# Optimization experiments

Hardware: AMD Instinct MI355X
Metric: run time of the kernel (lower is better)

## Reference

```python
import jax, jax.numpy as jnp
from jax import lax
import numpy as np

D_MODEL = 1024
BATCH = 16
SEQ = 2048
DEPTH = 1

LRU_WIDTH = 512
LRU_HEADS = 8
LRU_BLOCK = LRU_WIDTH // LRU_HEADS
CONV_WIDTH = 4
LRU_C = 8.0
NSA_Q_HEADS = 8
NSA_KV_HEADS = 2
NSA_GROUP = NSA_Q_HEADS // NSA_KV_HEADS
HEAD_DIM = 64
NSA_WIDTH = NSA_Q_HEADS * HEAD_DIM
KV_WIDTH = NSA_KV_HEADS * HEAD_DIM
CMP_BLOCK = 32
CMP_STRIDE = 16
CMP_HIDDEN = 256
SLC_BLOCK = 64
SLC_TOP_N = 16
N_LOCAL_BLOCKS = 2
WINDOW = 512
WIN_QBLOCK = 128
SLC_QCHUNK = 32
ROPE_THETA = 10000.0
MIX_WIDTH = LRU_WIDTH + NSA_WIDTH
IN_SPLIT_SIZES = (LRU_WIDTH, LRU_WIDTH, NSA_WIDTH, KV_WIDTH, KV_WIDTH, KV_WIDTH, KV_WIDTH,
                  KV_WIDTH, KV_WIDTH, 3 * NSA_Q_HEADS)
IN_COLS = sum(IN_SPLIT_SIZES)
D_FF = 2816
ALPHA = (2.0 * DEPTH) ** 0.25
BETA = (8.0 * DEPTH) ** -0.25
LN_EPS = 1e-5
RMS_EPS = 1e-6
NEG = -1e30


def layer_norm(x, g, b):
    xf = x.astype(jnp.float32)
    mu = jnp.mean(xf, -1, keepdims=True)
    var = jnp.mean(jnp.square(xf - mu), -1, keepdims=True)
    return ((xf - mu) * lax.rsqrt(var + LN_EPS) * g + b).astype(x.dtype)


def rms_norm(x, g):
    xf = x.astype(jnp.float32)
    y = xf * lax.rsqrt(jnp.mean(xf * xf, -1, keepdims=True) + RMS_EPS)
    return (y * g).astype(x.dtype)


def swiglu_ffn(x, w_in, w_out):
    gate, up = jnp.split(x @ w_in, 2, axis=-1)
    return (jax.nn.silu(gate) * up) @ w_out


def rope(x):
    S = x.shape[1]
    half = HEAD_DIM // 2
    inv = ROPE_THETA ** (-jnp.arange(half, dtype=jnp.float32) / half)
    ang = jnp.arange(S, dtype=jnp.float32)[:, None] * inv[None, :]
    cos = jnp.cos(ang)[None, :, None, :]
    sin = jnp.sin(ang)[None, :, None, :]
    x1 = x[..., :half].astype(jnp.float32)
    x2 = x[..., half:].astype(jnp.float32)
    out = jnp.concatenate([x1 * cos - x2 * sin, x2 * cos + x1 * sin], axis=-1)
    return out.astype(x.dtype)


def causal_conv(x, w, b):
    S = x.shape[1]
    xp = jnp.pad(x, ((0, 0), (CONV_WIDTH - 1, 0), (0, 0)))
    y = b
    for j in range(CONV_WIDTH):
        y = y + xp[:, j:j + S] * w[j]
    return y


def rg_lru(x, w_a, b_a, w_x, b_x, lam):
    B, S, C = x.shape
    xh = x.reshape(B, S, LRU_HEADS, LRU_BLOCK)
    r = jax.nn.sigmoid(jnp.einsum('bshi,hij->bshj', xh, w_a) + b_a).reshape(B, S, C)
    i = jax.nn.sigmoid(jnp.einsum('bshi,hij->bshj', xh, w_x) + b_x).reshape(B, S, C)
    log_a = -LRU_C * r.astype(jnp.float32) * jax.nn.softplus(-lam.astype(jnp.float32))
    a = jnp.exp(log_a)
    mult = jnp.sqrt(-jnp.expm1(2.0 * log_a))
    mult = jnp.where(jnp.arange(S)[None, :, None] == 0, 1.0, mult)
    u = mult * (i * x).astype(jnp.float32)

    def combine(c1, c2):
        a1, b1 = c1
        a2, b2 = c2
        return a1 * a2, a2 * b1 + b2

    _, h = lax.associative_scan(combine, (a, u), axis=1)
    return h.astype(x.dtype)


def compress_blocks(k, pe, w1, w2):
    B, S, G, D = k.shape
    n_seg = S // CMP_STRIDE
    r = CMP_BLOCK // CMP_STRIDE
    n_cmp = n_seg - r + 1
    seg = k.reshape(B, n_seg, CMP_STRIDE, G, D)
    blocks = jnp.concatenate([seg[:, j:j + n_cmp] for j in range(r)], axis=2)
    blocks = blocks + pe[:, None, :]
    flat = blocks.transpose(0, 3, 1, 2, 4).reshape(B, G, n_cmp, CMP_BLOCK * D)
    return jax.nn.silu(flat @ w1) @ w2


def cmp_to_slc_overlap(n_cmp, n_blk):
    cs = np.arange(n_cmp) * CMP_STRIDE
    ce = cs + CMP_BLOCK - 1
    ss = np.arange(n_blk) * SLC_BLOCK
    se = ss + SLC_BLOCK - 1
    return ((cs[:, None] <= se[None, :]) & (ce[:, None] >= ss[None, :])).astype(np.float32)


def nsa_attention(q, k_cmp, v_cmp, k_slc, v_slc, k_win, v_win, gate_logits,
                  cmp_pe_k, cmp_w1_k, cmp_w2_k, cmp_pe_v, cmp_w1_v, cmp_w2_v):
    B, S = q.shape[0], q.shape[1]
    G, R, D = NSA_KV_HEADS, NSA_GROUP, HEAD_DIM
    scale = HEAD_DIM ** -0.5
    t = jnp.arange(S)
    qg = q.reshape(B, S, G, R, D).transpose(0, 2, 3, 1, 4)

    kc = compress_blocks(k_cmp, cmp_pe_k, cmp_w1_k, cmp_w2_k)
    vc = compress_blocks(v_cmp, cmp_pe_v, cmp_w1_v, cmp_w2_v)
    n_cmp = kc.shape[2]
    cmp_end = jnp.arange(n_cmp) * CMP_STRIDE + CMP_BLOCK - 1
    cmp_mask = cmp_end[None, :] <= t[:, None]
    s_cmp = jnp.einsum('bgrsd,bgnd->bgrsn', qg, kc).astype(jnp.float32) * scale
    p_cmp = jax.nn.softmax(jnp.where(cmp_mask, s_cmp, NEG), axis=-1)
    p_cmp = p_cmp * cmp_mask.any(-1)[:, None]
    o_cmp = jnp.einsum('bgrsn,bgnd->bgrsd', p_cmp.astype(vc.dtype), vc)

    n_blk = S // SLC_BLOCK
    overlap = jnp.asarray(cmp_to_slc_overlap(n_cmp, n_blk))
    imp = jnp.einsum('bgrsn,nj->bgsj', p_cmp, overlap)
    j = jnp.arange(n_blk)
    blk_valid = (j * SLC_BLOCK)[None, :] <= t[:, None]
    back = (t // SLC_BLOCK)[:, None] - j[None, :]
    forced = (j[None, :] == 0) | ((back >= 0) & (back < N_LOCAL_BLOCKS))
    score = jnp.where(blk_valid, jnp.where(forced, jnp.inf, imp), -jnp.inf)
    n_sel = min(SLC_TOP_N, n_blk)
    top_val, top_idx = lax.top_k(score, n_sel)
    sel_valid = top_val > -jnp.inf

    kb = k_slc.transpose(0, 2, 1, 3).reshape(B, G, n_blk, SLC_BLOCK, D)
    vb = v_slc.transpose(0, 2, 1, 3).reshape(B, G, n_blk, SLC_BLOCK, D)
    n_chunk = S // SLC_QCHUNK
    n_keys = n_sel * SLC_BLOCK
    q_ch = jnp.moveaxis(qg.reshape(B, G, R, n_chunk, SLC_QCHUNK, D), 3, 0)
    i_ch = jnp.moveaxis(top_idx.reshape(B, G, n_chunk, SLC_QCHUNK, n_sel), 2, 0)
    m_ch = jnp.moveaxis(sel_valid.reshape(B, G, n_chunk, SLC_QCHUNK, n_sel), 2, 0)
    starts = jnp.arange(n_chunk) * SLC_QCHUNK
    b_ix = jnp.arange(B)[:, None, None, None]
    g_ix = jnp.arange(G)[None, :, None, None]
    offs = jnp.arange(SLC_BLOCK)

    def sel_chunk(args):
        qc, ic, mc, c0 = args
        kg = kb[b_ix, g_ix, ic].reshape(B, G, SLC_QCHUNK, n_keys, D)
        vg = vb[b_ix, g_ix, ic].reshape(B, G, SLC_QCHUNK, n_keys, D)
        kpos = (ic[..., None] * SLC_BLOCK + offs).reshape(B, G, SLC_QCHUNK, n_keys)
        kval = jnp.broadcast_to(mc[..., None], mc.shape + (SLC_BLOCK,)).reshape(B, G, SLC_QCHUNK, n_keys)
        tq = c0 + jnp.arange(SLC_QCHUNK)
        mask = kval & (kpos <= tq[None, None, :, None])
        s = jnp.einsum('bgrtd,bgtkd->bgrtk', qc, kg).astype(jnp.float32) * scale
        p = jax.nn.softmax(jnp.where(mask[:, :, None], s, NEG), axis=-1)
        return jnp.einsum('bgrtk,bgtkd->bgrtd', p.astype(vg.dtype), vg)

    o_slc = lax.map(sel_chunk, (q_ch, i_ch, m_ch, starts))
    o_slc = jnp.moveaxis(o_slc, 0, 3).reshape(B, G, R, S, D)

    span = WINDOW + WIN_QBLOCK
    n_wb = S // WIN_QBLOCK
    pad = ((0, 0), (0, 0), (WINDOW, 0), (0, 0))
    kw = jnp.pad(k_win.transpose(0, 2, 1, 3), pad)
    vw = jnp.pad(v_win.transpose(0, 2, 1, 3), pad)
    q_wb = jnp.moveaxis(qg.reshape(B, G, R, n_wb, WIN_QBLOCK, D), 3, 0)

    def win_block(args):
        qb, i = args
        s0 = i * WIN_QBLOCK
        kk = lax.dynamic_slice_in_dim(kw, s0, span, axis=2)
        vv = lax.dynamic_slice_in_dim(vw, s0, span, axis=2)
        tq = s0 + jnp.arange(WIN_QBLOCK)
        kp = s0 - WINDOW + jnp.arange(span)
        diff = tq[:, None] - kp[None, :]
        mask = (diff >= 0) & (diff < WINDOW) & (kp >= 0)[None, :]
        s = jnp.einsum('bgrtd,bgkd->bgrtk', qb, kk).astype(jnp.float32) * scale
        p = jax.nn.softmax(jnp.where(mask, s, NEG), axis=-1)
        return jnp.einsum('bgrtk,bgkd->bgrtd', p.astype(vv.dtype), vv)

    o_win = lax.map(win_block, (q_wb, jnp.arange(n_wb)))
    o_win = jnp.moveaxis(o_win, 0, 3).reshape(B, G, R, S, D)

    g = jax.nn.sigmoid(gate_logits.reshape(B, S, G, R, 3).transpose(0, 2, 3, 1, 4))
    o = g[..., 0:1] * o_cmp + g[..., 1:2] * o_slc + g[..., 2:3] * o_win
    return o.transpose(0, 3, 1, 2, 4).reshape(B, S, NSA_WIDTH)


def hybrid_mixer(x, w_in, conv_w, conv_b, lru_w_a, lru_b_a, lru_w_x, lru_b_x, lru_lam,
                 cmp_pe_k, cmp_w1_k, cmp_w2_k, cmp_pe_v, cmp_w1_v, cmp_w2_v,
                 gn_lru, gn_nsa, w_out):
    B, S, _ = x.shape
    proj = x @ w_in
    cuts = np.cumsum(IN_SPLIT_SIZES)[:-1].tolist()
    (lru_x, lru_gate, q, k_cmp, v_cmp, k_slc, v_slc, k_win, v_win,
     gate_logits) = jnp.split(proj, cuts, axis=-1)

    h = rg_lru(causal_conv(lru_x, conv_w, conv_b), lru_w_a, lru_b_a, lru_w_x, lru_b_x, lru_lam)
    y_lru = h * jax.nn.gelu(lru_gate)

    def heads(a, n):
        return a.reshape(B, S, n, HEAD_DIM)
    y_nsa = nsa_attention(rope(heads(q, NSA_Q_HEADS)),
                          rope(heads(k_cmp, NSA_KV_HEADS)), heads(v_cmp, NSA_KV_HEADS),
                          rope(heads(k_slc, NSA_KV_HEADS)), heads(v_slc, NSA_KV_HEADS),
                          rope(heads(k_win, NSA_KV_HEADS)), heads(v_win, NSA_KV_HEADS),
                          gate_logits, cmp_pe_k, cmp_w1_k, cmp_w2_k, cmp_pe_v, cmp_w1_v, cmp_w2_v)

    y = jnp.concatenate([rms_norm(y_lru, gn_lru), rms_norm(y_nsa, gn_nsa)], axis=-1)
    return y @ w_out


def setup_inputs(seed: int = 0) -> dict:
    key = jax.random.key(seed)
    ks = jax.random.split(key, 32)
    f32 = jnp.float32
    L = DEPTH

    def nrm(k, shape, scale):
        return jax.random.normal(k, shape, f32) * scale

    u = jax.random.uniform(ks[12], (L, LRU_WIDTH), f32, 0.9, 0.999)
# ... rest of the reference not shown
```

## Files before the change

kernel.hip:

```cpp
#include <hip/hip_runtime.h>
#include <hip/hip_cooperative_groups.h>
#include <cstdio>
#include <cstdint>
namespace cg = cooperative_groups;

#define LAS __attribute__((address_space(3)))
typedef unsigned short bf16_t;
typedef short bf16x8 __attribute__((ext_vector_type(8)));
typedef short s16x4 __attribute__((ext_vector_type(4)));
typedef float f32x4 __attribute__((ext_vector_type(4)));
typedef float f32x16 __attribute__((ext_vector_type(16)));
typedef unsigned u32x4 __attribute__((ext_vector_type(4)));
typedef unsigned u32x2 __attribute__((ext_vector_type(2)));
typedef float f32x2_t __attribute__((ext_vector_type(2)));
typedef __bf16 bf16x2_t __attribute__((ext_vector_type(2)));

constexpr int DM = 1024, NBATCH = 16, SEQ = 2048, MTOK = NBATCH * SEQ;
constexpr int DFF = 2816, NFF2 = 5632, INCOLS = 2328, NPROJ = 2560;
constexpr float ALPHA = 1.189207115002721f;
constexpr float LN_EPS = 1e-5f, RMS_EPS = 1e-6f;
constexpr float L2E = 1.4426950408889634f;

constexpr size_t MiB = 1u << 20;
constexpr size_t WS_W1A = 2 * MiB, WS_W1B = 14 * MiB, WS_WMI = 20 * MiB, WS_WMO = 26 * MiB, WS_W2A = 28 * MiB, WS_W2B = 40 * MiB;
// ... 263 lines not shown
    const int n4 = (lane & 7) * 4; const bool ok = (n0 + n4) < N;
    f32x4 ld[8];
#pragma unroll
    for (int i = 0; i < 8; ++i) { const int kk = 8 * i + (lane >> 3); ld[i] = ok ? *(const f32x4*)(W + (size_t)(k0 + kk) * N + n0 + n4) : (f32x4){0.f, 0.f, 0.f, 0.f}; }
#pragma unroll
    for (int i = 0; i < 8; ++i) { const int kk = 8 * i + (lane >> 3); LAS float* d = scr + kk * 33 + n4; d[0] = ld[i][0]; d[1] = ld[i][1]; d[2] = ld[i][2]; d[3] = ld[i][3]; }
    LDS_WAIT(); asm volatile("" ::: "memory");
    const int c = lane & 7;
#pragma unroll
    for (int j = 0; j < 4; ++j) {
        const int n = (lane >> 3) + 8 * j;
        if (n0 + n < N) {
            const LAS float* s = scr + n;
            float e[8];
#pragma unroll
            for (int q = 0; q < 8; ++q) { const int kk = KPERM ? ((q & 1) * 32 + 4 * c + (q >> 1)) : (8 * c + q); e[q] = s[kk * 33]; }
            const int dn = MAP == 1 ? map_swiglu(n0 + n) : (MAP == 2 ? map_proj(n0 + n) : (n0 + n));
            u32x4 o; o.x = pk2(e[0], e[1]); o.y = pk2(e[2], e[3]); o.z = pk2(e[4], e[5]); o.w = pk2(e[6], e[7]);
            *(u32x4*)(WT + (size_t)dn * K + k0 + 8 * c) = o;
        }
    }
    LDS_WAIT(); asm volatile("" ::: "memory");
}

__device__ __forceinline__ void p_prologue(Frame& F) {
    LAS float* scr = (LAS float*)(F.lds + F.wave * 16384);
    const int gw = F.bid * NWAVES + F.wave, NGW = F.G * NWAVES;
    bf16_t* W1A = (bf16_t*)(F.ws + WS_W1A); bf16_t* W1B = (bf16_t*)(F.ws + WS_W1B); bf16_t* WMI = (bf16_t*)(F.ws + WS_WMI); bf16_t* WMO = (bf16_t*)(F.ws + WS_WMO);
    bf16_t* W2A = (bf16_t*)(F.ws + WS_W2A); bf16_t* W2B = (bf16_t*)(F.ws + WS_W2B); bf16_t* WC1 = (bf16_t*)(F.ws + WS_WC1);
    constexpr int I_A = (DM / 64) * (NFF2 / 32), I_B = (DFF / 64) * (DM / 32), I_MI = (DM / 64) * ((INCOLS + 31) / 32), I_MO = (DM / 64) * (DM / 32), I_C = (2048 / 64) * (256 / 32);
    constexpr int NITEMS = 2 * I_A + 2 * I_B + I_MI + I_MO + 2 * I_C;
    for (int it = gw; it < NITEMS; it += NGW) {
        int r = it;
        if (r < I_A) { tr_item<1, false>(INP(1), DM, NFF2, W1A, scr, r, F.lane); continue; } r -= I_A;
        if (r < I_A) { tr_item<1, false>(INP(24), DM, NFF2, W2A, scr, r, F.lane); continue; } r -= I_A;
        if (r < I_B) { tr_item<0, false>(INP(2), DFF, DM, W1B, scr, r, F.lane); continue; } r -= I_B;
        if (r < I_B) { tr_item<0, false>(INP(25), DFF, DM, W2B, scr, r, F.lane); continue; } r -= I_B;
        if (r < I_MI) { tr_item<2, false>(INP(5), DM, INCOLS, WMI, scr, r, F.lane); continue; } r -= I_MI;
        if (r < I_MO) { tr_item<0, false>(INP(21), DM, DM, WMO, scr, r, F.lane); continue; } r -= I_MO;
        if (r < I_C) { tr_item<0, true>(INP(14), 2048, 256, WC1, scr, r, F.lane); continue; } r -= I_C;
        tr_item<0, false>(INP(17), 2048, 256, WC1 + (size_t)256 * 2048, scr, r, F.lane);
    }
    const int gt = F.bid * NTHREADS + F.tid, NGT = F.G * NTHREADS;
    { u32x4* z = (u32x4*)(WMI + (size_t)INCOLS * DM); const int nz = (NPROJ - INCOLS) * DM / 8;
      for (int i = gt; i < nz; i += NGT) z[i] = (u32x4){0u, 0u, 0u, 0u}; }
    { float* R = (float*)(F.ws + WS_ROPE);
      for (int i = gt; i < 2048 * 32; i += NGT) {
          const int t = i >> 5, k = i & 31;
          const float inv = __builtin_amdgcn_exp2f(-(float)k * 0.41524101186092029f);
          const float ang = (float)t * inv;
          const float kk = rintf(ang * 0.15915494309189535f);
          float rr = fmaf(-kk, 6.28318548202514648f, ang); rr = fmaf(-kk, -1.74845553e-7f, rr);
          const float fr = rr * 0.15915494309189535f;
          R[2 * i] = __builtin_amdgcn_cosf(fr); R[2 * i + 1] = __builtin_amdgcn_sinf(fr);
      } }
    { const float* x = INP(0); bf16_t* XB = (bf16_t*)(F.ws + WS_AB);
      for (int m = 2 * gw; m < MTOK; m += 2 * NGW) {
          const f32x4* xr = (const f32x4*)(x + (size_t)m * DM) + F.lane; u32x2* o = (u32x2*)(XB + (size_t)m * DM) + F.lane;
          f32x4 v[8];
#pragma unroll
          for (int j = 0; j < 8; ++j) v[j] = xr[64 * j];
#pragma unroll
          for (int j = 0; j < 8; ++j) o[64 * j] = (u32x2){pk2(v[j][0], v[j][1]), pk2(v[j][2], v[j][3])};
      } }
    if (F.bid < 64) {
        __syncthreads();
        const int wsel = F.bid >> 5, nb0 = (F.bid & 31) * 8;
        const float* pe = INP(wsel == 0 ? 13 : 16); const float* w1 = INP(wsel == 0 ? 14 : 17);
        float acc8[8];
#pragma unroll
        for (int e = 0; e < 8; ++e) acc8[e] = 0.f;
#pragma unroll
        for (int r4 = 0; r4 < 4; ++r4) {
            const int kk = F.tid * 4 + r4; const float pv = pe[kk];
            const f32x4 a = *(const f32x4*)(w1 + (size_t)kk * 256 + nb0), b = *(const f32x4*)(w1 + (size_t)kk * 256 + nb0 + 4);
            acc8[0] += pv * a[0]; acc8[1] += pv * a[1]; acc8[2] += pv * a[2]; acc8[3] += pv * a[3]; acc8[4] += pv * b[0]; acc8[5] += pv * b[1]; acc8[6] += pv * b[2]; acc8[7] += pv * b[3];
        }
        LAS float* red = (LAS float*)F.lds;
#pragma unroll
        for (int e = 0; e < 8; ++e) { const float sv = wave_sum(acc8[e]); if (F.lane == 0) red[F.wave * 8 + e] = sv; }
        __syncthreads();
        if (F.tid < 8) { float t = 0.f;
#pragma unroll
            for (int wv = 0; wv < 8; ++wv) t += red[wv * 8 + F.tid];
            ((float*)(F.ws + WS_CBIAS))[wsel * 256 + nb0 + F.tid] = t; }
        __syncthreads();
    }
}

template <bool OUT_F32>
__device__ __forceinline__ void p_layernorm(Frame& F, const bf16_t* Z, const float* g, const float* bta, bf16_t* OB, float* OF) {
    const int gw = F.bid * NWAVES + F.wave, NGW = F.G * NWAVES;
    float gv[16], bv[16];
#pragma unroll
    for (int e = 0; e < 16; ++e) { gv[e] = g[16 * F.lane + e]; bv[e] = bta[16 * F.lane + e]; }
    for (int m = 2 * gw; m < MTOK; m += 2 * NGW) {
        u32x4 raw[2][2];
#pragma unroll
        for (int rr = 0; rr < 2; ++rr) { const u32x4* zr = (const u32x4*)(Z + (size_t)(m + rr) * DM + 16 * F.lane); raw[rr][0] = zr[0]; raw[rr][1] = zr[1]; }
#pragma unroll
        for (int rr = 0; rr < 2; ++rr) {
            float v[16];
            const u32x4 a = raw[rr][0], b = raw[rr][1];
            v[0] = bflo(a.x); v[1] = bfhi(a.x); v[2] = bflo(a.y); v[3] = bfhi(a.y); v[4] = bflo(a.z); v[5] = bfhi(a.z); v[6] = bflo(a.w); v[7] = bfhi(a.w);
            v[8] = bflo(b.x); v[9] = bfhi(b.x); v[10] = bflo(b.y); v[11] = bfhi(b.y); v[12] = bflo(b.z); v[13] = bfhi(b.z); v[14] = bflo(b.w); v[15] = bfhi(b.w);
            float s = 0.f;
#pragma unroll
            for (int e = 0; e < 16; ++e) s += v[e];
            const float mean = wave_sum(s) * (1.f / DM); float s2 = 0.f;
#pragma unroll
            for (int e = 0; e < 16; ++e) { v[e] -= mean; s2 += v[e] * v[e]; }
            const float rstd = 1.f / sqrtf(wave_sum(s2) * (1.f / DM) + LN_EPS);
#pragma unroll
            for (int e = 0; e < 16; ++e) v[e] = v[e] * rstd * gv[e] + bv[e];
            if (OUT_F32) {
                f32x4* o = (f32x4*)(OF + (size_t)(m + rr) * DM + 16 * F.lane);
                o[0] = (f32x4){v[0], v[1], v[2], v[3]}; o[1] = (f32x4){v[4], v[5], v[6], v[7]}; o[2] = (f32x4){v[8], v[9], v[10], v[11]}; o[3] = (f32x4){v[12], v[13], v[14], v[15]};
            } else {
                u32x4* o = (u32x4*)(OB + (size_t)(m + rr) * DM + 16 * F.lane);
                u32x4 oa, ob; oa.x = pk2(v[0], v[1]); oa.y = pk2(v[2], v[3]); oa.z = pk2(v[4], v[5]); oa.w = pk2(v[6], v[7]);
                ob.x = pk2(v[8], v[9]); ob.y = pk2(v[10], v[11]); ob.z = pk2(v[12], v[13]); ob.w = pk2(v[14], v[15]);
                o[0] = oa; o[1] = ob;
            }
        }
    }
}

__device__ __forceinline__ void p_rmsnorm(Frame& F, bf16_t* Y, const float* gl, const float* gn) {
    const int gw = F.bid * NWAVES + F.wave, NGW = F.G * NWAVES;
    const float* gp = (F.lane < 32) ? (gl + 16 * F.lane) : (gn + 16 * (F.lane - 32));
    float gvv[16];
#pragma unroll
    for (int e = 0; e < 16; ++e) gvv[e] = gp[e];
    for (int m = gw; m < MTOK; m += NGW) {
        u32x4* yr = (u32x4*)(Y + (size_t)m * DM + 16 * F.lane);
        const u32x4 a = yr[0], b = yr[1];
        float v[16];
        v[0] = bflo(a.x); v[1] = bfhi(a.x); v[2] = bflo(a.y); v[3] = bfhi(a.y); v[4] = bflo(a.z); v[5] = bfhi(a.z); v[6] = bflo(a.w); v[7] = bfhi(a.w);
        v[8] = bflo(b.x); v[9] = bfhi(b.x); v[10] = bflo(b.y); v[11] = bfhi(b.y); v[12] = bflo(b.z); v[13] = bfhi(b.z); v[14] = bflo(b.w); v[15] = bfhi(b.w);
        float s = 0.f;
#pragma unroll
        for (int e = 0; e < 16; ++e) s += v[e] * v[e];
#pragma unroll
        for (int o = 1; o < 32; o <<= 1) s += __shfl_xor(s, o);
        const float r = 1.f / sqrtf(s * (1.f / 512.f) + RMS_EPS);
#pragma unroll
        for (int e = 0; e < 16; ++e) v[e] = v[e] * r * gvv[e];
        u32x4 oa, ob; oa.x = pk2(v[0], v[1]); oa.y = pk2(v[2], v[3]); oa.z = pk2(v[4], v[5]); oa.w = pk2(v[6], v[7]);
        ob.x = pk2(v[8], v[9]); ob.y = pk2(v[10], v[11]); ob.z = pk2(v[12], v[13]); ob.w = pk2(v[14], v[15]);
        yr[0] = oa; yr[1] = ob;
    }
}

__device__ __forceinline__ void p_kcvc(Frame& F) {
    const int gw = F.bid * NWAVES + F.wave, NGW = F.G * NWAVES;
    const bf16_t* HID = (const bf16_t*)(F.ws + WS_HID); bf16_t* KC = (bf16_t*)(F.ws + WS_KC); bf16_t* VCT = (bf16_t*)(F.ws + WS_VCT);
    for (int it = gw; it < 2 * 4096; it += NGW) {
        const int which = it >> 12, row = it & 4095, d = F.lane;
        const float* w2 = INP(which == 0 ? 15 : 18);
        const u32x4* hr = (const u32x4*)(HID + ((size_t)which * 4096 + row) * 256);
        float s = 0.f;
        for (int j8 = 0; j8 < 32; ++j8) {
            const u32x4 h = hr[j8]; const float* wp = w2 + (size_t)(8 * j8) * 64 + d;
            s += bflo(h.x) * wp[0] + bfhi(h.x) * wp[64] + bflo(h.y) * wp[128] + bfhi(h.y) * wp[192] + bflo(h.z) * wp[256] + bfhi(h.z) * wp[320] + bflo(h.w) * wp[384] + bfhi(h.w) * wp[448];
        }
        const unsigned hb = pk2(s, 0.f) & 0xffffu;
        if (which == 0) KC[(size_t)row * 64 + rope_d(d)] = (bf16_t)hb;
        else { const int bg = row >> 7, n = row & 127; VCT[((size_t)bg * 64 + d) * 128 + n] = (bf16_t)hb; }
    }
}

constexpr int LR2_XC = 0, LR2_XCW = 9216, LR2_SUM = 8 * 9216;
__device__ __forceinline__ void lru_unit(Frame& F, int u) {
    const int b = u >> 4, h = (u >> 1) & 7, jh = u & 1;
    const int lane = F.lane, w = F.wave, quad = lane >> 4, l16 = lane & 15, ca0 = 8 * (lane & 7), tg = lane >> 3;
    const bf16_t* PROJ = (const bf16_t*)(F.ws + WS_ACT); bf16_t* Y = (bf16_t*)(F.ws + WS_Y);
    LAS unsigned char* xc = F.lds + LR2_XC + w * LR2_XCW;
    LAS float* SUM = (LAS float*)(F.lds + LR2_SUM);
    bf16x8 wf[2][2][2];
#pragma unroll
    for (int gsel = 0; gsel < 2; ++gsel)
#pragma unroll
        for (int nt = 0; nt < 2; ++nt)
#pragma unroll
            for (int sk = 0; sk < 2; ++sk) {
                const float* wsrc = INP(gsel == 0 ? 8 : 10) + ((size_t)(h * 64 + sk * 32 + quad * 8)) * 64 + 32 * jh + nt * 16 + l16;
                u32x4 pw; pw.x = pk2(wsrc[0], wsrc[64]); pw.y = pk2(wsrc[128], wsrc[192]); pw.z = pk2(wsrc[256], wsrc[320]); pw.w = pk2(wsrc[384], wsrc[448]);
                wf[gsel][nt][sk] = __builtin_bit_cast(bf16x8, pw);
            }
    float ba[2], bx[2], c8[2];
#pragma unroll
    for (int nt = 0; nt < 2; ++nt) { const int c = 64 * h + 32 * jh + nt * 16 + l16; ba[nt] = INP(9)[c]; bx[nt] = INP(11)[c]; c8[nt] = 8.0f * log1pf(expf(-INP(12)[c])); }
    float cw[4][8], cb[8];
#pragma unroll
    for (int e = 0; e < 8; ++e) { cb[e] = INP(7)[64 * h + ca0 + e];
#pragma unroll
        for (int jt = 0; jt < 4; ++jt) cw[jt][e] = INP(6)[jt * 512 + 64 * h + ca0 + e]; }
    float hin[2] = {0.f, 0.f};
#pragma unroll 1
    for (int pass = 0; pass < 2; ++pass) {
        float hc[2] = {hin[0], hin[1]}, pc[2] = {1.f, 1.f};
#pragma unroll 1
        for (int sub = 0; sub < 4; ++sub) {
            const int t0 = 256 * w + 64 * sub;
            {
                u32x4 raw[11];
#pragma unroll
                for (int k = 0; k < 11; ++k) { const int ts = t0 + 8 * tg - 3 + k; raw[k] = (ts >= 0) ? *(const u32x4*)(PROJ + ((size_t)(b * 2048 + ts)) * NPROJ + 64 * h + ca0) : (u32x4){0u, 0u, 0u, 0u}; }
#pragma unroll
                for (int i = 0; i < 8; ++i) {
                    float a[8];
#pragma unroll
                    for (int e = 0; e < 8; ++e) a[e] = cb[e];
#pragma unroll
                    for (int jt = 0; jt < 4; ++jt) { const u32x4 rw = raw[i + jt];
                        a[0] += cw[jt][0] * bflo(rw.x); a[1] += cw[jt][1] * bfhi(rw.x); a[2] += cw[jt][2] * bflo(rw.y); a[3] += cw[jt][3] * bfhi(rw.y);
                        a[4] += cw[jt][4] * bflo(rw.z); a[5] += cw[jt][5] * bfhi(rw.z); a[6] += cw[jt][6] * bflo(rw.w); a[7] += cw[jt][7] * bfhi(rw.w); }
                    u32x4 pw; pw.x = pk2(a[0], a[1]); pw.y = pk2(a[2], a[3]); pw.z = pk2(a[4], a[5]); pw.w = pk2(a[6], a[7]);
                    *(LAS u32x4*)(xc + (8 * tg + i) * 144 + ca0 * 2) = pw;
                }
            }
#pragma unroll 1
            for (int mt = 0; mt < 4; ++mt) {
                const bf16x8 af0 = *(const LAS bf16x8*)(xc + (16 * mt + l16) * 144 + (quad * 8) * 2), af1 = *(const LAS bf16x8*)(xc + (16 * mt + l16) * 144 + (32 + quad * 8) * 2);
                const int trow = t0 + 16 * mt + quad * 4;
                float gt[2][4];
                if (pass == 1) {
#pragma unroll
                    for (int nt = 0; nt < 2; ++nt)
#pragma unroll
                        for (int j = 0; j < 4; ++j) gt[nt][j] = bf2f(PROJ[((size_t)(b * 2048 + trow + j)) * NPROJ + 512 + 64 * h + 32 * jh + nt * 16 + l16]);
                }
                f32x4 acc[2][2];
#pragma unroll
                for (int gsel = 0; gsel < 2; ++gsel)
#pragma unroll
                    for (int nt = 0; nt < 2; ++nt) { f32x4 c = {0.f, 0.f, 0.f, 0.f}; c = __builtin_amdgcn_mfma_f32_16x16x32_bf16(af0, wf[gsel][nt][0], c, 0, 0, 0); c = __builtin_amdgcn_mfma_f32_16x16x32_bf16(af1, wf[gsel][nt][1], c, 0, 0, 0); acc[gsel][nt] = c; }
#pragma unroll
                for (int nt = 0; nt < 2; ++nt) {
                    float av[4], uv[4];
#pragma unroll
                    for (int j = 0; j < 4; ++j) {
                        const float xcv = bf2f(*(const LAS bf16_t*)(xc + (16 * mt + quad * 4 + j) * 144 + (32 * jh + nt * 16 + l16) * 2));
                        const float r = fsigmoid(acc[0][nt][j] + ba[nt]), ig = fsigmoid(acc[1][nt][j] + bx[nt]);
                        const float la = -c8[nt] * r, x2 = 2.0f * la;
                        av[j] = __builtin_amdgcn_exp2f(la * L2E);
                        const float em = (x2 > -0.3f) ? x2 * (1.0f + x2 * (0.5f + x2 * (0.16666667f + x2 * (0.041666668f + x2 * (0.0083333338f + x2 * 0.0013888889f)))))
                                                      : (__builtin_amdgcn_exp2f(x2 * L2E) - 1.0f);
                        const float mult = (trow + j == 0) ? 1.0f : __builtin_amdgcn_sqrtf(-em);
                        uv[j] = mult * ig * xcv;
                    }
                    float P = av[0], H = uv[0];
#pragma unroll
                    for (int j = 1; j < 4; ++j) { H = av[j] * H + uv[j]; P *= av[j]; }
                    float Pp = __shfl_up(P, 16), Hp = __shfl_up(H, 16);
                    if (quad >= 1) { H = P * Hp + H; P = Pp * P; }
                    Pp = __shfl_up(P, 32); Hp = __shfl_up(H, 32);
                    if (quad >= 2) { H = P * Hp + H; P = Pp * P; }
                    const float Pt = __shfl(P, 48 + l16), Ht = __shfl(H, 48 + l16);
                    if (pass == 1) {
                        float Pe = __shfl_up(P, 16), He = __shfl_up(H, 16);
                        if (quad == 0) { Pe = 1.0f; He = 0.0f; }
                        float hq = Pe * hc[nt] + He;
#pragma unroll
                        for (int j = 0; j < 4; ++j) {
                            hq = av[j] * hq + uv[j];
                            const float x = gt[nt][j], z = 0.7978845608028654f * (x + 0.044715f * x * x * x);
                            const float th = 1.0f - 2.0f * __builtin_amdgcn_rcpf(1.0f + __builtin_amdgcn_exp2f(2.0f * z * L2E));
                            const float yv = hq * (0.5f * x * (1.0f + th));
                            Y[((size_t)(b * 2048 + trow + j)) * DM + 64 * h + 32 * jh + nt * 16 + l16] = (bf16_t)(pk2(yv, 0.f) & 0xffffu);
                        }
                    }
                    hc[nt] = Pt * hc[nt] + Ht; pc[nt] *= Pt;
                }
            }
        }
        if (pass == 0) {
            if (quad == 0) {
#pragma unroll
                for (int nt = 0; nt < 2; ++nt) { SUM[(w * 32 + nt * 16 + l16) * 2] = pc[nt]; SUM[(w * 32 + nt * 16 + l16) * 2 + 1] = hc[nt]; }
            }
            __syncthreads();
            for (int w2 = 0; w2 < w; ++w2) {
#pragma unroll
                for (int nt = 0; nt < 2; ++nt) hin[nt] = SUM[(w2 * 32 + nt * 16 + l16) * 2] * hin[nt] + SUM[(w2 * 32 + nt * 16 + l16) * 2 + 1];
            }
        }
    }
    __syncthreads();
}

constexpr int AT_KC = 0, AT_VC = 18432, AT_K = 35328, AT_V = 44544, AT_IMPP = 53248, AT_IMP = 87040, AT_SEL = 95488;
__device__ __forceinline__ int crow(int r, int hi) { return (r & 3) + 8 * (r >> 2) + 4 * hi; }
#define MFMA32(a, b, c) __builtin_amdgcn_mfma_f32_32x32x16_bf16((a), (b), (c), 0, 0, 0)
__device__ __forceinline__ f32x16 qk_tile(const LAS unsigned char* Kl, int krow0, const bf16x8 (&qf)[4], int i, int hi) {
    f32x16 p;
#pragma unroll
    for (int r = 0; r < 16; ++r) p[r] = 0.f;
    const LAS unsigned char* kp = Kl + (krow0 + i) * 144 + hi * 16;
#pragma unroll
    for (int d0 = 0; d0 < 4; ++d0) { const bf16x8 a = *(const LAS bf16x8*)(kp + d0 * 32); p = MFMA32(a, qf[d0], p); }
    return p;
}
__device__ __forceinline__ bf16x8 pack8(const f32x16& p, int s) {
    u32x4 w; w.x = pk2(p[8 * s], p[8 * s + 1]); w.y = pk2(p[8 * s + 2], p[8 * s + 3]); w.z = pk2(p[8 * s + 4], p[8 * s + 5]); w.w = pk2(p[8 * s + 6], p[8 * s + 7]);
    return __builtin_bit_cast(bf16x8, w);
}
__device__ __forceinline__ void pv_step(f32x16 (&o)[2], const LAS unsigned char* Vl, int VS, int kbase, bf16x8 pb, int i, int hi) {
#pragma unroll
    for (int d0t = 0; d0t < 2; ++d0t) {
        const LAS unsigned char* vp = Vl + (32 * d0t + i) * VS + (kbase + 4 * hi) * 2;
        const s16x4 lo = *(const LAS s16x4*)vp, hi4 = *(const LAS s16x4*)(vp + 16);
        const bf16x8 a = __builtin_shufflevector(lo, hi4, 0, 1, 2, 3, 4, 5, 6, 7);
        o[d0t] = MFMA32(a, pb, o[d0t]);
    }
}
template <int MODE>
__device__ __forceinline__ void attn_branch(const bf16_t* Kg, const bf16_t* VTg, int kt_lo, int kt_hi, unsigned selw, unsigned unionmask, int tq,
                                            const bf16x8 (&qf)[4], LAS unsigned char* lds, int tid, int i, int hi, float gate, f32x16 (&tot)[2]) {
    f32x16 o[2];
#pragma unroll
    for (int r = 0; r < 16; ++r) { o[0][r] = 0.f; o[1][r] = 0.f; }
    float m = -INFINITY, l = 0.f;
    for (int kt = kt_lo; kt <= kt_hi; ++kt) {
        if (MODE == 1 && !((unionmask >> kt) & 1u)) continue;
        {
            const int row = tid >> 3, ch = tid & 7;
            const u32x4 kv = *(const u32x4*)(Kg + (size_t)(kt * 64 + row) * NPROJ + ch * 8);
            const u32x4 vv = *(const u32x4*)(VTg + (size_t)row * 2048 + kt * 64 + ch * 8);
            *(LAS u32x4*)(lds + AT_K + row * 144 + ch * 16) = kv;
            LAS u32x2* vd = (LAS u32x2*)(lds + AT_V + row * 136 + ch * 16); vd[0] = (u32x2){vv.x, vv.y}; vd[1] = (u32x2){vv.z, vv.w};
        }
        __syncthreads();
        f32x16 p0 = qk_tile(lds + AT_K, 0, qf, i, hi), p1 = qk_tile(lds + AT_K, 32, qf, i, hi);
        const bool selbit = (MODE == 1) ? (((selw >> kt) & 1u) != 0u) : true;
        float mx = -INFINITY;
        const int rel = tq - kt * 64 - 4 * hi;
#pragma unroll
        for (int r = 0; r < 16; ++r) {
            const int cr0 = (r & 3) + 8 * (r >> 2), cr1 = cr0 + 32;
            const bool v0 = selbit && cr0 <= rel && (MODE == 1 || cr0 >= rel - 511);
            const bool v1 = selbit && cr1 <= rel && (MODE == 1 || cr1 >= rel - 511);
            p0[r] = v0 ? p0[r] : -INFINITY; p1[r] = v1 ? p1[r] : -INFINITY;
            mx = fmaxf(mx, fmaxf(p0[r], p1[r]));
        }
        mx = fmaxf(mx, __shfl_xor(mx, 32));
        const float mnew = fmaxf(m, mx), msafe = (mnew == -INFINITY) ? 0.f : mnew;
        const float alpha = __builtin_amdgcn_exp2f((m - msafe) * L2E);
        float ls = 0.f;
#pragma unroll
        for (int r = 0; r < 16; ++r) { p0[r] = __builtin_amdgcn_exp2f((p0[r] - msafe) * L2E); p1[r] = __builtin_amdgcn_exp2f((p1[r] - msafe) * L2E); ls += p0[r] + p1[r]; }
        l = l * alpha + ls; m = mnew;
#pragma unroll
        for (int r = 0; r < 16; ++r) { o[0][r] *= alpha; o[1][r] *= alpha; }
        pv_step(o, lds + AT_V, 136, 0, pack8(p0, 0), i, hi);
        pv_step(o, lds + AT_V, 136, 16, pack8(p0, 1), i, hi);
        pv_step(o, lds + AT_V, 136, 32, pack8(p1, 0), i, hi);
        pv_step(o, lds + AT_V, 136, 48, pack8(p1, 1), i, hi);
        __syncthreads();
    }
    l += __shfl_xor(l, 32);
    const float sc = gate / l;
#pragma unroll
    for (int r = 0; r < 16; ++r) { tot[0][r] += o[0][r] * sc; tot[1][r] += o[1][r] * sc; }
}

__device__ __forceinline__ void attn_unit(Frame& F, int b, int g, int qt) {
    const int tid = F.tid, lane = F.lane, w = F.wave, i = lane & 31, hi = lane >> 5, r = w >> 1;
    const int bg = b * 2 + g, t0 = qt * 64, tl = 32 * (w & 1) + i, tq = t0 + tl;
    const size_t row = (size_t)b * 2048 + tq;
    LAS unsigned char* lds = F.lds;
    const bf16_t* PROJ = (const bf16_t*)(F.ws + WS_ACT); bf16_t* Y = (bf16_t*)(F.ws + WS_Y);
    const bf16_t* KC = (const bf16_t*)(F.ws + WS_KC); const bf16_t* VCT = (const bf16_t*)(F.ws + WS_VCT); const bf16_t* VT = (const bf16_t*)(F.ws + WS_VT);
    bf16x8 qf[4];
    { const bf16_t* qp = PROJ + row * NPROJ + 1024 + 64 * (4 * g + r) + 8 * hi;
#pragma unroll
      for (int d0 = 0; d0 < 4; ++d0) qf[d0] = *(const bf16x8*)(qp + 16 * d0); }
    float g0, g1, g2;
    { const bf16_t* gp = PROJ + row * NPROJ + 2304 + (4 * g + r) * 3; g0 = fsigmoid(bf2f(gp[0])); g1 = fsigmoid(bf2f(gp[1])); g2 = fsigmoid(bf2f(gp[2])); }
#pragma unroll
    for (int c2 = 0; c2 < 2; ++c2) {
        const int idx = tid + NTHREADS * c2;
        { const int rk = idx >> 3, ch = idx & 7; const u32x4 v = *(const u32x4*)(KC + ((size_t)bg * 128 + rk) * 64 + ch * 8); *(LAS u32x4*)(lds + AT_KC + rk * 144 + ch * 16) = v; }
        { const int rd = idx >> 4, ch = idx & 15; const u32x4 v = *(const u32x4*)(VCT + ((size_t)bg * 64 + rd) * 128 + ch * 8);
          LAS u32x2* vd = (LAS u32x2*)(lds + AT_VC + rd * 264 + ch * 16); vd[0] = (u32x2){v.x, v.y}; vd[1] = (u32x2){v.z, v.w}; }
    }
    __syncthreads();
    f32x16 tot[2];
    {
        f32x16 p[4];
#pragma unroll
        for (int kt = 0; kt < 4; ++kt) p[kt] = qk_tile(lds + AT_KC, 32 * kt, qf, i, hi);
        const int nv = tq >= 31 ? (((tq - 31) >> 4) + 1) : 0;
        const int nvl = nv - 4 * hi;
        float mx = -INFINITY;
#pragma unroll
        for (int kt = 0; kt < 4; ++kt)
#pragma unroll
            for (int rr = 0; rr < 16; ++rr) { const int nc = 32 * kt + (rr & 3) + 8 * (rr >> 2); p[kt][rr] = (nc < nvl) ? p[kt][rr] : -INFINITY; mx = fmaxf(mx, p[kt][rr]); }
        mx = fmaxf(mx, __shfl_xor(mx, 32));
        const float msafe = (mx == -INFINITY) ? 0.f : mx;
        float ls = 0.f;
#pragma unroll
        for (int kt = 0; kt < 4; ++kt)
#pragma unroll
            for (int rr = 0; rr < 16; ++rr) { p[kt][rr] = __builtin_amdgcn_exp2f((p[kt][rr] - msafe) * L2E); ls += p[kt][rr]; }
        ls += __shfl_xor(ls, 32);
        const float inv = ls > 0.f ? 1.0f / ls : 0.f;
#pragma unroll
        for (int kt = 0; kt < 4; ++kt)
#pragma unroll
            for (int rr = 0; rr < 16; ++rr) p[kt][rr] *= inv;
        float Qs[16], rl[16];
#pragma unroll
        for (int q4 = 0; q4 < 16; ++q4) {
            const int kt = q4 >> 2, g4 = q4 & 3;
            Qs[q4] = (p[kt][4 * g4] + p[kt][4 * g4 + 1]) + (p[kt][4 * g4 + 2] + p[kt][4 * g4 + 3]);
            rl[q4] = __shfl_xor(p[kt][4 * g4 + 3], 32);
        }
        LAS float* impp = (LAS float*)(lds + AT_IMPP) + (r * 64 + tl) * 33;
#pragma unroll
        for (int q4 = 0; q4 < 16; ++q4) {
            const float ex = hi ? rl[q4] : (q4 > 0 ? rl[q4 > 0 ? q4 - 1 : 0] : 0.f);
            impp[8 * (q4 >> 2) + 2 * (q4 & 3) + hi] = Qs[q4] + ex;
        }
        f32x16 o[2];
#pragma unroll
        for (int rr = 0; rr < 16; ++rr) { o[0][rr] = 0.f; o[1][rr] = 0.f; }
#pragma unroll
        for (int kt = 0; kt < 4; ++kt)
#pragma unroll
            for (int s = 0; s < 2; ++s) pv_step(o, lds + AT_VC, 264, 32 * kt + 16 * s, pack8(p[kt], s), i, hi);
#pragma unroll
        for (int rr = 0; rr < 16; ++rr) { tot[0][rr] = o[0][rr] * g0; tot[1][rr] = o[1][rr] * g0; }
    }
    __syncthreads();
    {
        LAS float* IMPP = (LAS float*)(lds + AT_IMPP); LAS float* IMP = (LAS float*)(lds + AT_IMP); LAS unsigned* SEL = (LAS unsigned*)(lds + AT_SEL);
#pragma unroll
        for (int it = 0; it < 4; ++it) {
            const int idx = tid + NTHREADS * it, tt = idx >> 5, j = idx & 31;
            IMP[tt * 33 + j] = ((IMPP[(0 * 64 + tt) * 33 + j] + IMPP[(1 * 64 + tt) * 33 + j]) + IMPP[(2 * 64 + tt) * 33 + j]) + IMPP[(3 * 64 + tt) * 33 + j];
        }
        __syncthreads();
#pragma unroll 1
        for (int it = 0; it < 4; ++it) {
            const int idx = tid + NTHREADS * it, tt = idx >> 5, j = idx & 31;
            const float v = IMP[tt * 33 + j];
            int cnt = 0;
#pragma unroll 2
            for (int j2 = 1; j2 <= qt - 2; ++j2) { const float v2 = IMP[tt * 33 + j2]; cnt += ((v2 > v) || (v2 == v && j2 < j)) ? 1 : 0; }
            const bool forced = (j == 0) || (j == qt) || (j == qt - 1);
            const bool sel = (j <= qt) && (forced || (j >= 1 && j <= qt - 2 && cnt < 13));
            const unsigned long long bal = __ballot(sel);
            if ((lane & 31) == 0) SEL[tt] = (lane < 32) ? (unsigned)bal : (unsigned)(bal >> 32);
        }
        __syncthreads();
    }
    unsigned selw, unionmask;
    { LAS unsigned* SEL = (LAS unsigned*)(lds + AT_SEL); selw = SEL[tl]; unsigned uu = SEL[lane];
#pragma unroll
      for (int o = 1; o < 64; o <<= 1) uu |= __shfl_xor(uu, o);
      unionmask = uu; }
    unionmask = __builtin_amdgcn_readfirstlane(unionmask);
    attn_branch<0>(PROJ + (size_t)b * 2048 * NPROJ + 2048 + 64 * g, VT + ((size_t)(32 + bg) * 64) * 2048, qt - 8 > 0 ? qt - 8 : 0, qt, 0u, 0u, tq, qf, lds, tid, i, hi, g2, tot);
    attn_branch<1>(PROJ + (size_t)b * 2048 * NPROJ + 1792 + 64 * g, VT + ((size_t)bg * 64) * 2048, 0, qt, selw, unionmask, tq, qf, lds, tid, i, hi, g1, tot);
    bf16_t* yp = Y + row * DM + 512 + 64 * (4 * g + r);
#pragma unroll
    for (int d0t = 0; d0t < 2; ++d0t)
#pragma unroll
        for (int g4 = 0; g4 < 4; ++g4) {
            const int d = 32 * d0t + 8 * g4 + 4 * hi;
            *(u32x2*)(yp + d) = (u32x2){pk2(tot[d0t][4 * g4], tot[d0t][4 * g4 + 1]), pk2(tot[d0t][4 * g4 + 2], tot[d0t][4 * g4 + 3])};
        }
}


#define XB_TMO      128
#define XB_XCNT(j)  (256  + 64 * (j))
#define XB_XSUB(j)  (1280 + 64 * (j))
#define XB_XGEN(j)  (2304 + 64 * (j))
#define XB_TOP      3328
#define XB_TOPGEN   3392
#define XCD_BAR_WORDS 3456
#define XB_SPIN_CAP (1u << 20)
__device__ __forceinline__ unsigned xb_ld(unsigned* p)              { return __hip_atomic_load(p, __ATOMIC_RELAXED, __HIP_MEMORY_SCOPE_AGENT); }
__device__ __forceinline__ unsigned xb_add(unsigned* p, unsigned v) { return __hip_atomic_fetch_add(p, v, __ATOMIC_RELAXED, __HIP_MEMORY_SCOPE_AGENT); }
__device__ __forceinline__ unsigned xb_xcc_id() { return (unsigned)__builtin_amdgcn_s_getreg((3 << 11) | 20) & 0xFu; }
#define XB_SPIN(cond, bar) do { unsigned _sp = 0; while (cond) { __builtin_amdgcn_s_sleep(1); \
    if ((++_sp & 255u) == 0u) { if (xb_ld(&(bar)[XB_TMO])) break; if (_sp > XB_SPIN_CAP) { atomicAdd(&(bar)[XB_TMO], 1u); break; } } } } while (0)
struct XcdBarrier { unsigned* bar; unsigned x; volatile LAS unsigned* st; };
__device__ __forceinline__ XcdBarrier xcd_barrier_post(unsigned* bar, volatile LAS unsigned* st) {
    XcdBarrier b; b.bar = bar; b.x = xb_xcc_id(); b.st = st;
    if (threadIdx.x == 0) (void)xb_add(&bar[XB_XCNT(b.x)], 1u);
    return b;
}
__device__ __forceinline__ void xcd_barrier_complete(unsigned* bar, unsigned x, unsigned& nloc, unsigned& nx) {
    const unsigned G = gridDim.x * gridDim.y * gridDim.z;
    unsigned sum, cnt, mine, sp = 0u;
    for (;;) {
        sum = 0u; cnt = 0u; mine = 0u;
#pragma unroll
        for (unsigned j = 0; j < 16; ++j) { const unsigned c = xb_ld(&bar[XB_XCNT(j)]); sum += c; cnt += (c > 0u) ? 1u : 0u; mine = (j == x) ? c : mine; }
        if (sum == G) break;
        __builtin_amdgcn_s_sleep(1);
        if ((++sp & 255u) == 0u) { if (xb_ld(&bar[XB_TMO])) break; if (sp > XB_SPIN_CAP) { atomicAdd(&bar[XB_TMO], 1u); break; } }
    }
    nloc = mine > 0u ? mine : 1u; nx = cnt > 0u ? cnt : 1u;
}
__device__ __forceinline__ void xcd_barrier(const XcdBarrier& b) {
    asm volatile("s_waitcnt vmcnt(0)" ::: "memory");
    __syncthreads();
    if (threadIdx.x == 0) {
        unsigned* bar = b.bar;
        __builtin_amdgcn_s_waitcnt(0);
        unsigned nloc = b.st[0], nx = b.st[1];
        if (nloc == 0u) { xcd_barrier_complete(bar, b.x, nloc, nx); b.st[0] = nloc; b.st[1] = nx; }
        const unsigned old = xb_add(&bar[XB_XSUB(b.x)], 1u);
        const unsigned gen = old / nloc;
        if (old + 1u == (gen + 1u) * nloc) {
            __builtin_amdgcn_fence(__ATOMIC_RELEASE, "agent");
            asm volatile("s_waitcnt vmcnt(0)" ::: "memory");
            const unsigned og = xb_add(&bar[XB_TOP], 1u);
            const unsigned tg = og / nx;
            if (og + 1u == (tg + 1u) * nx) xb_add(&bar[XB_TOPGEN], 1u);
            else XB_SPIN(xb_ld(&bar[XB_TOPGEN]) == tg, bar);
            __builtin_amdgcn_fence(__ATOMIC_ACQUIRE, "agent");
            xb_add(&bar[XB_XGEN(b.x)], 1u);
            asm volatile("s_waitcnt vmcnt(0)" ::: "memory");
        } else {
            XB_SPIN(xb_ld(&bar[XB_XGEN(b.x)]) == gen, bar);
            __builtin_amdgcn_fence(__ATOMIC_ACQUIRE, "agent");
            asm volatile("s_waitcnt vmcnt(0)" ::: "memory");
        }
    }
    __syncthreads();
}

__global__ void __launch_bounds__(NTHREADS, 2) hymba_fwd(Args args) {
    extern __shared__ __attribute__((aligned(16))) unsigned char lds_raw[];
    cg::grid_group grid = cg::this_grid();
    Frame F;
    F.lds = (LAS unsigned char*)lds_raw;
    F.G = gridDim.x;
    if (threadIdx.x < 64) ((LAS unsigned*)(F.lds + 131072))[threadIdx.x] = 0u;
    __syncthreads();
    const XcdBarrier xbar = xcd_barrier_post((unsigned*)(args.ws + WS_CTL), (volatile LAS unsigned*)(F.lds + 131072));
    if (args.ph_hi > 1000) grid.sync();

    const int lo = args.ph_lo, hi = args.ph_hi;
#define RELAUNDER() do { int tv = threadIdx.x; asm volatile("" : "+v"(tv)); F.tid = tv; F.lane = tv & 63; F.wave = __builtin_amdgcn_readfirstlane(tv >> 6); \
        int bv = blockIdx.x; asm volatile("" : "+s"(bv)); F.bid = bv; \
        const __attribute__((address_space(4))) unsigned long long* kv = (const __attribute__((address_space(4))) unsigned long long*)__builtin_amdgcn_kernarg_segment_ptr(); asm volatile("" : "+s"(kv)); F.kp = kv; \
        F.ws = (unsigned char*)kv[29]; F.out = (float*)kv[28]; } while (0)
#ifndef REPMASK
#define REPMASK 0
#endif
#define PH(k) if (lo <= (k) && (k) < hi) for (int rep_ = 0; rep_ < 1 + ((REPMASK >> (k)) & 1); ++rep_)
#define SEAM(k) do { if ((k) + 1 < hi || rep_ < ((REPMASK >> (k)) & 1)) xcd_barrier(xbar); } while (0)
#define WSB(off) ((bf16_t*)(F.ws + (off)))

    PH(0) { RELAUNDER();
#ifndef NO_P0
        p_prologue(F);
#endif
        SEAM(0); }
    PH(1) { RELAUNDER();
        pg8::Gemm g{WSB(WS_AB), WSB(WS_W1A), MTOK, NFF2, DM, DM}; pg8::StaticOrder S; S.init(MTOK, NFF2, F.G, F.bid); pg8::EpiSwiGLU E{WSB(WS_ACT)};
#ifndef NO_P1
        pg8::gemm_phase<pg8::EpiSwiGLU, DM, DM>(F.lds, g, S, E, F.tid);
#endif
        SEAM(1); }
    PH(2) { RELAUNDER();
        pg8::Gemm g{WSB(WS_ACT), WSB(WS_W1B), MTOK, DM, DFF, DFF}; pg8::StaticOrder S; S.init(MTOK, DM, F.G, F.bid); pg8::EpiResid E{WSB(WS_AB), WSB(WS_Y), ALPHA, 0.5f};
#ifndef NO_P2
        pg8::gemm_phase<pg8::EpiResid, DFF, DFF>(F.lds, g, S, E, F.tid);
#endif
        SEAM(2); }
    PH(3) { RELAUNDER(); p_layernorm<false>(F, WSB(WS_Y), INP(3), INP(4), WSB(WS_AB), nullptr); SEAM(3); }
    PH(4) { RELAUNDER();
        pg8::Gemm g{WSB(WS_AB), WSB(WS_WMI), MTOK, NPROJ, DM, DM}; pg8::StaticOrder S; S.init(MTOK, NPROJ, F.G, F.bid);
        pg8::EpiProj E{WSB(WS_ACT), WSB(WS_KCV), WSB(WS_VT), (const float*)(F.ws + WS_ROPE)};
#ifndef NO_P4
        pg8::gemm_phase<pg8::EpiProj, DM, DM>(F.lds, g, S, E, F.tid);
#endif
        SEAM(4); }
    PH(5) { RELAUNDER();
        const int ncmp = (F.G > 64) ? 32 : 0;
        if (F.bid < 32) {
            const int which = F.bid >> 4;
            pg8::Gemm g{WSB(WS_KCV) + (size_t)which * 32 * 2048 * 64, WSB(WS_WC1) + (size_t)which * 256 * 2048, 4096, 256, 2048, 1024};
            pg8::StaticOrder S; S.init(4096, 256, F.G > 16 ? F.G : 16, F.bid & 15);
            pg8::EpiCmp E{WSB(WS_HID) + (size_t)which * 4096 * 256, (const float*)(F.ws + WS_CBIAS) + which * 256};
#ifndef NO_P5A
            pg8::gemm_phase<pg8::EpiCmp, 2048, 1024>(F.lds, g, S, E, F.tid);
#endif
        }
        if (F.bid >= ncmp) for (int u = F.bid - ncmp; u < 256; u += F.G - ncmp) {
#ifndef NO_P5B
            lru_unit(F, u);
#endif
        }
        SEAM(5); }
    PH(6) { RELAUNDER(); p_kcvc(F); SEAM(6); }
    PH(7) { RELAUNDER();
        for (int L = F.bid; L < 1024; L += F.G) {
            const int rd = L >> 8, c = L & 255, bg = c & 31, a = c >> 5;
            const int qt = rd == 0 ? 31 - a : (rd == 1 ? 16 + a : (rd == 2 ? 15 - a : a));
#ifndef NO_P7
            attn_unit(F, bg >> 1, bg & 1, qt);
#endif
        }
        SEAM(7); }
    PH(8) { RELAUNDER(); p_rmsnorm(F, WSB(WS_Y), INP(19), INP(20)); SEAM(8); }
    PH(9) { RELAUNDER();
        pg8::Gemm g{WSB(WS_Y), WSB(WS_WMO), MTOK, DM, DM, DM}; pg8::StaticOrder S; S.init(MTOK, DM, F.G, F.bid); pg8::EpiResid E{WSB(WS_AB), WSB(WS_ACT), ALPHA, 1.0f};
#ifndef NO_P9
        pg8::gemm_phase<pg8::EpiResid, DM, DM>(F.lds, g, S, E, F.tid);
#endif
        SEAM(9); }
    PH(10) { RELAUNDER(); p_layernorm<false>(F, WSB(WS_ACT), INP(22), INP(23), WSB(WS_AB), nullptr); SEAM(10); }
    PH(11) { RELAUNDER();
        pg8::Gemm g{WSB(WS_AB), WSB(WS_W2A), MTOK, NFF2, DM, DM}; pg8::StaticOrder S; S.init(MTOK, NFF2, F.G, F.bid); pg8::EpiSwiGLU E{WSB(WS_ACT)};
#ifndef NO_P1
        pg8::gemm_phase<pg8::EpiSwiGLU, DM, DM>(F.lds, g, S, E, F.tid);
#endif
        SEAM(11); }
    PH(12) { RELAUNDER();
        pg8::Gemm g{WSB(WS_ACT), WSB(WS_W2B), MTOK, DM, DFF, DFF}; pg8::StaticOrder S; S.init(MTOK, DM, F.G, F.bid); pg8::EpiResid E{WSB(WS_AB), WSB(WS_Y), ALPHA, 0.5f};
#ifndef NO_P2
        pg8::gemm_phase<pg8::EpiResid, DFF, DFF>(F.lds, g, S, E, F.tid);
#endif
        SEAM(12); }
    PH(13) { RELAUNDER(); p_layernorm<true>(F, WSB(WS_Y), INP(26), INP(27), nullptr, F.out); }
}

extern "C" void kernel_launch(void* const* d_in, const int* in_sizes, int n_in, void* d_out, int out_size, void* d_ws, size_t ws_size, hipStream_t stream) {
    static int grid = 0;
    if (grid == 0) {
        if (n_in != 28 || out_size != MTOK * DM || ws_size < WS_END) { fprintf(stderr, "kernel_launch: unexpected shapes (n_in %d out %d ws %zu)\n", n_in, out_size, ws_size); grid = -1; return; }
        int dev = 0, cus = 0, per_cu = 0;
        (void)hipGetDevice(&dev); (void)hipDeviceGetAttribute(&cus, hipDeviceAttributeMultiprocessorCount, dev);
        if (hipFuncSetAttribute((const void*)hymba_fwd, hipFuncAttributeMaxDynamicSharedMemorySize, LDS_BYTES) != hipSuccess) { fprintf(stderr, "kernel_launch: hipFuncSetAttribute failed\n"); grid = -1; return; }
        if (hipOccupancyMaxActiveBlocksPerMultiprocessor(&per_cu, (const void*)hymba_fwd, NTHREADS, LDS_BYTES) != hipSuccess || per_cu < 1) { fprintf(stderr, "kernel_launch: occupancy query failed (%d)\n", per_cu); (void)hipGetLastError(); per_cu = 1; }
        if (per_cu > 1) per_cu = 1;
        grid = cus * per_cu;
        if (grid <= 0) { grid = -1; return; }
    }
    if (grid < 0) return;
    if (hipMemsetAsync((char*)d_ws + WS_CTL, 0, CTL_BYTES, stream) != hipSuccess) { fprintf(stderr, "kernel_launch: memset failed\n"); return; }
    Args a{};
    for (int i = 0; i < 28; ++i) a.in[i] = (const float*)d_in[i];
    a.out = (float*)d_out; a.ws = (unsigned char*)d_ws; a.ph_lo = 0; a.ph_hi = NPHASE;
    void* kargs[] = {&a};
    hipError_t e = hipLaunchCooperativeKernel((const void*)hymba_fwd, dim3(grid), dim3(NTHREADS), kargs, LDS_BYTES, stream);
    if (e != hipSuccess) fprintf(stderr, "kernel_launch: cooperative launch failed: %s (grid %d)\n", hipGetErrorString(e), grid);
}
```

Baseline: 1.881 ms.

## Fuse compression second layer into phase 5 with MFMA and prefetch attention tiles

Removes the separate phase-6 scalar compression projection and folds it into phase 5. Each compression block now runs the second linear layer right after its own GEMM tile, using bf16 MFMA with the weight transposed into LDS, which drops one grid-wide barrier. The attention loop now walks only the set tile bits via ctz and register-prefetches the next K/V tile while the current one is computed. In exchange there are extra LDS staging and fences on the compression blocks, and the result depends on S.next returning the same tile the block just produced.

```diff
diff --git a/kernel.hip b/kernel.hip
--- a/kernel.hip
+++ b/kernel.hip
@@ -439,22 +439,37 @@
     }
 }
 
-__device__ __forceinline__ void p_kcvc(Frame& F) {
-    const int gw = F.bid * NWAVES + F.wave, NGW = F.G * NWAVES;
-    const bf16_t* HID = (const bf16_t*)(F.ws + WS_HID); bf16_t* KC = (bf16_t*)(F.ws + WS_KC); bf16_t* VCT = (bf16_t*)(F.ws + WS_VCT);
-    for (int it = gw; it < 2 * 4096; it += NGW) {
-        const int which = it >> 12, row = it & 4095, d = F.lane;
-        const float* w2 = INP(which == 0 ? 15 : 18);
-        const u32x4* hr = (const u32x4*)(HID + ((size_t)which * 4096 + row) * 256);
-        float s = 0.f;
-        for (int j8 = 0; j8 < 32; ++j8) {
-            const u32x4 h = hr[j8]; const float* wp = w2 + (size_t)(8 * j8) * 64 + d;
-            s += bflo(h.x) * wp[0] + bfhi(h.x) * wp[64] + bflo(h.y) * wp[128] + bfhi(h.y) * wp[192] + bflo(h.z) * wp[256] + bfhi(h.z) * wp[320] + bflo(h.w) * wp[384] + bfhi(h.w) * wp[448];
-        }
-        const unsigned hb = pk2(s, 0.f) & 0xffffu;
-        if (which == 0) KC[(size_t)row * 64 + rope_d(d)] = (bf16_t)hb;
-        else { const int bg = row >> 7, n = row & 127; VCT[((size_t)bg * 64 + d) * 128 + n] = (bf16_t)hb; }
-    }
+__device__ __forceinline__ void cmp_second(Frame& F, int which, int pm) {
+    const int lane = F.lane, quad = lane >> 4, l16 = lane & 15;
+    const float* w2 = INP(which == 0 ? 15 : 18);
+    LAS bf16_t* WT = (LAS bf16_t*)F.lds;
+    for (int idx = F.tid; idx < 256 * 64; idx += NTHREADS) { const int k = idx >> 6, d = idx & 63; WT[d * 264 + k] = (bf16_t)(pk2(w2[idx], 0.f) & 0xffffu); }
+    __builtin_amdgcn_fence(__ATOMIC_RELEASE, "agent");
+    __syncthreads();
+    __builtin_amdgcn_fence(__ATOMIC_ACQUIRE, "agent");
+    const bf16_t* HID = (const bf16_t*)(F.ws + WS_HID) + ((size_t)which * 4096 + 256 * pm) * 256;
+    bf16_t* KC = (bf16_t*)(F.ws + WS_KC); bf16_t* VCT = (bf16_t*)(F.ws + WS_VCT);
+#pragma unroll 1
+    for (int mi = 0; mi < 2; ++mi) {
+        const int r0 = (2 * F.wave + mi) * 16;
+        bf16x8 af[8];
+#pragma unroll
+        for (int ks = 0; ks < 8; ++ks) af[ks] = *(const bf16x8*)(HID + (size_t)(r0 + l16) * 256 + ks * 32 + quad * 8);
+#pragma unroll
+        for (int nt = 0; nt < 4; ++nt) {
+            f32x4 c = {0.f, 0.f, 0.f, 0.f};
+#pragma unroll
+            for (int ks = 0; ks < 8; ++ks) { const bf16x8 bfr = *(const LAS bf16x8*)(WT + (nt * 16 + l16) * 264 + ks * 32 + quad * 8); c = __builtin_amdgcn_mfma_f32_16x16x32_bf16(af[ks], bfr, c, 0, 0, 0); }
+#pragma unroll
+            for (int j = 0; j < 4; ++j) {
+                const int row = 256 * pm + r0 + quad * 4 + j, d = nt * 16 + l16;
+                const bf16_t hb = (bf16_t)(pk2(c[j], 0.f) & 0xffffu);
+                if (which == 0) KC[(size_t)row * 64 + rope_d(d)] = hb;
+                else VCT[((size_t)(row >> 7) * 64 + d) * 128 + (row & 127)] = hb;
+            }
+        }
+    }
+    __syncthreads();
 }
 
 constexpr int LR2_XC = 0, LR2_XCW = 9216, LR2_SUM = 8 * 9216;
@@ -609,16 +624,20 @@
 #pragma unroll
     for (int r = 0; r < 16; ++r) { o[0][r] = 0.f; o[1][r] = 0.f; }
     float m = -INFINITY, l = 0.f;
-    for (int kt = kt_lo; kt <= kt_hi; ++kt) {
-        if (MODE == 1 && !((unionmask >> kt) & 1u)) continue;
+    const int ldrow = tid >> 3, ldch = tid & 7;
+    const bf16_t* kgp = Kg + (size_t)ldrow * NPROJ + ldch * 8;
+    const bf16_t* vgp = VTg + (size_t)ldrow * 2048 + ldch * 8;
+    unsigned todo = (MODE == 1) ? (unionmask & (kt_hi >= 31 ? 0xffffffffu : ((2u << kt_hi) - 1u))) : (((kt_hi >= 31) ? 0xffffffffu : ((2u << kt_hi) - 1u)) & ~((1u << kt_lo) - 1u));
+    u32x4 kv = {0u, 0u, 0u, 0u}, vv = {0u, 0u, 0u, 0u};
+    if (todo) { const int k0 = __builtin_ctz(todo); kv = *(const u32x4*)(kgp + (size_t)k0 * 64 * NPROJ); vv = *(const u32x4*)(vgp + k0 * 64); }
+    while (todo) {
+        const int kt = __builtin_ctz(todo); todo &= todo - 1u;
         {
-            const int row = tid >> 3, ch = tid & 7;
-            const u32x4 kv = *(const u32x4*)(Kg + (size_t)(kt * 64 + row) * NPROJ + ch * 8);
-            const u32x4 vv = *(const u32x4*)(VTg + (size_t)row * 2048 + kt * 64 + ch * 8);
-            *(LAS u32x4*)(lds + AT_K + row * 144 + ch * 16) = kv;
-            LAS u32x2* vd = (LAS u32x2*)(lds + AT_V + row * 136 + ch * 16); vd[0] = (u32x2){vv.x, vv.y}; vd[1] = (u32x2){vv.z, vv.w};
+            *(LAS u32x4*)(lds + AT_K + ldrow * 144 + ldch * 16) = kv;
+            LAS u32x2* vd = (LAS u32x2*)(lds + AT_V + ldrow * 136 + ldch * 16); vd[0] = (u32x2){vv.x, vv.y}; vd[1] = (u32x2){vv.z, vv.w};
         }
         __syncthreads();
+        if (todo) { const int kn = __builtin_ctz(todo); kv = *(const u32x4*)(kgp + (size_t)kn * 64 * NPROJ); vv = *(const u32x4*)(vgp + kn * 64); }
         f32x16 p0 = qk_tile(lds + AT_K, 0, qf, i, hi), p1 = qk_tile(lds + AT_K, 32, qf, i, hi);
         const bool selbit = (MODE == 1) ? (((selw >> kt) & 1u) != 0u) : true;
         float mx = -INFINITY;
@@ -882,14 +901,14 @@
 #ifndef NO_P5A
             pg8::gemm_phase<pg8::EpiCmp, 2048, 1024>(F.lds, g, S, E, F.tid);
 #endif
+            pg8::Unit cu; if (S.next(0, cu)) cmp_second(F, which, cu.pm);
         }
         if (F.bid >= ncmp) for (int u = F.bid - ncmp; u < 256; u += F.G - ncmp) {
 #ifndef NO_P5B
             lru_unit(F, u);
 #endif
         }
-        SEAM(5); }
-    PH(6) { RELAUNDER(); p_kcvc(F); SEAM(6); }
+        SEAM(6); }
     PH(7) { RELAUNDER();
         for (int L = F.bid; L < 1024; L += F.G) {
             const int rd = L >> 8, c = L & 255, bg = c & 31, a = c >> 5;
```

Measured after the change: 1.834 ms. -2.5%, faster.
